# Performance work log

Measured on AMD Instinct MI355X. Metric: run time of the kernel, lower is better.

Reference implementation:

```python
import jax, jax.numpy as jnp
from jax import lax

D_MODEL = 1024
BATCH = 1
SEQ = 16384
DEPTH = 4

PLE_DIM = 256
SC_WIDTH = 512
SC_CONV = 3
GLA_HEADS = 4
GLA_DK = 64
GLA_DV = 128
GLA_GATE_RANK = 16
GLA_TAU = 16.0
GLA_CHUNK = 64
MLA_HEADS = 4
MLA_NOPE = 128
MLA_ROPE = 64
MLA_V = 128
MLA_Q_RANK = 256
MLA_KV_RANK = 128
ROPE_THETA = 10000.0
Q_BLOCK = 128
N_GROUPS = 8
EXPERTS_PER_GROUP = 8
N_EXPERTS = N_GROUPS * EXPERTS_PER_GROUP
TOP_K = 2
EXPERT_HIDDEN = 256
MOE_BLOCK = 128
DN_ALPHA = (2 * DEPTH) ** 0.25
DN_BETA = (8 * DEPTH) ** -0.25
LN_EPS = 1e-5
RMS_EPS = 1e-6

GLA_QK = GLA_HEADS * GLA_DK
GLA_VW = GLA_HEADS * GLA_DV
MLA_QK = MLA_NOPE + MLA_ROPE
MLA_VW = MLA_HEADS * MLA_V
IN_SPLIT_SIZES = (SC_WIDTH, SC_WIDTH, SC_WIDTH,
                  GLA_QK, GLA_QK, GLA_VW, GLA_GATE_RANK, GLA_VW,
                  MLA_Q_RANK, MLA_KV_RANK, MLA_ROPE,
                  D_MODEL, D_MODEL, D_MODEL)
IN_WIDTH = 3 * SC_WIDTH + 2 * GLA_QK + 2 * GLA_VW + GLA_GATE_RANK + MLA_Q_RANK + MLA_KV_RANK + MLA_ROPE + 3 * D_MODEL
BR_WIDTH = SC_WIDTH + GLA_VW + MLA_VW


def _split_points():
    pts, acc = [], 0
    for s in IN_SPLIT_SIZES[:-1]:
        acc += s
        pts.append(acc)
    return pts


def layer_norm(x, g, b):
    xf = x.astype(jnp.float32)
    mu = jnp.mean(xf, axis=-1, keepdims=True)
    xc = xf - mu
    var = jnp.mean(xc * xc, axis=-1, keepdims=True)
    return (xc * lax.rsqrt(var + LN_EPS) * g + b).astype(x.dtype)


def rms_norm(x, g):
    xf = x.astype(jnp.float32)
    return (xf * lax.rsqrt(jnp.mean(xf * xf, axis=-1, keepdims=True) + RMS_EPS) * g).astype(x.dtype)


def rope_tables(positions, dim):
    inv = 1.0 / (ROPE_THETA ** (jnp.arange(0, dim, 2, dtype=jnp.float32) / dim))
    ang = positions.astype(jnp.float32)[..., None] * inv
    return jnp.cos(ang), jnp.sin(ang)


def apply_rope(x, cos, sin):
    xf = x.astype(jnp.float32)
    x1, x2 = jnp.split(xf, 2, axis=-1)
    c, s = cos[:, :, None, :], sin[:, :, None, :]
    return jnp.concatenate([x1 * c - x2 * s, x1 * s + x2 * c], axis=-1).astype(x.dtype)


def short_gated_conv(b_gate, c_gate, xv, w_conv):
    u = c_gate * xv
    y = lax.conv_general_dilated(u, w_conv[:, None, :].astype(u.dtype), window_strides=(1,),
                                 padding=[(SC_CONV - 1, 0)],
                                 dimension_numbers=('NWC', 'WIO', 'NWC'),
                                 feature_group_count=u.shape[-1])
    return b_gate * y


def gla_chunked(q, k, v, log_a, r, norm_g):
    B, S, _ = q.shape
    C, N, H = GLA_CHUNK, S // GLA_CHUNK, GLA_HEADS
    f32 = jnp.float32
    qf = q.astype(f32).reshape(B, N, C, H, GLA_DK) * (GLA_DK ** -0.5)
    kf = k.astype(f32).reshape(B, N, C, H, GLA_DK)
    vf = v.astype(f32).reshape(B, N, C, H, GLA_DV)
    g = log_a.astype(f32).reshape(B, N, C, H, GLA_DK)
    b = jnp.cumsum(g, axis=2)
    b_last = b[:, :, -1]
    q_e = qf * jnp.exp(b)
    k_e = kf * jnp.exp(-b)
    k_t = kf * jnp.exp(b_last[:, :, None] - b)
    causal = jnp.tril(jnp.ones((C, C), dtype=bool))
    a = jnp.einsum('bnihd,bnjhd->bnhij', q_e, k_e)
    a = jnp.where(causal, a, 0.0)
    o_intra = jnp.einsum('bnhij,bnjhe->bnihe', a, vf)
    kv = jnp.einsum('bnjhd,bnjhe->bnhde', k_t, vf)
    decay = jnp.exp(b_last)

    def step(state, inp):
        kv_n, d_n = inp
        return d_n[..., None] * state + kv_n, state

    _, s_prev = lax.scan(step, jnp.zeros((B, H, GLA_DK, GLA_DV), f32),
                         (jnp.moveaxis(kv, 1, 0), jnp.moveaxis(decay, 1, 0)))
    s_prev = jnp.moveaxis(s_prev, 0, 1)
    o_inter = jnp.einsum('bnihd,bnhde->bnihe', q_e, s_prev)
    o = (o_intra + o_inter).reshape(B, S, H, GLA_DV)
    o = rms_norm(o, norm_g) * jax.nn.silu(r.astype(f32).reshape(B, S, H, GLA_DV))
    return o.reshape(B, S, GLA_VW).astype(v.dtype)


def causal_block_attention(q, k, v):
    B, S, H, Dh = q.shape
    nqb = S // Q_BLOCK
    scale = Dh ** -0.5
    qb = jnp.moveaxis(q.reshape(B, nqb, Q_BLOCK, H, Dh), 1, 0)
    k_pos = jnp.arange(S)

    def one_block(args):
        q_blk, blk = args
        s = jnp.einsum('bqhd,bkhd->bhqk', q_blk, k, preferred_element_type=jnp.float32) * scale
        q_pos = blk * Q_BLOCK + jnp.arange(Q_BLOCK)
        s = jnp.where(k_pos[None, :] <= q_pos[:, None], s, -jnp.inf)
        pr = jax.nn.softmax(s, axis=-1)
        return jnp.einsum('bhqk,bkhd->bqhd', pr.astype(v.dtype), v)

    out = lax.map(one_block, (qb, jnp.arange(nqb)))
    return jnp.moveaxis(out, 0, 1).reshape(B, S, H, v.shape[-1])


def mla(c_q, c_kv, k_rope_raw, q_norm_g, kv_norm_g, w_uq, w_ukv, cos, sin):
    B, S, _ = c_q.shape
    H = MLA_HEADS
    q = (rms_norm(c_q, q_norm_g) @ w_uq).reshape(B, S, H, MLA_QK)
    q_nope, q_rope = q[..., :MLA_NOPE], q[..., MLA_NOPE:]
    kv = (rms_norm(c_kv, kv_norm_g) @ w_ukv).reshape(B, S, H, MLA_NOPE + MLA_V)
    k_nope, v = kv[..., :MLA_NOPE], kv[..., MLA_NOPE:]
    q_rope = apply_rope(q_rope, cos, sin)
    k_rope = apply_rope(k_rope_raw[:, :, None, :], cos, sin)
    q = jnp.concatenate([q_nope, q_rope], axis=-1)
    k = jnp.concatenate([k_nope, jnp.broadcast_to(k_rope, (B, S, H, MLA_ROPE))], axis=-1)
    return causal_block_attention(q, k, v).reshape(B, S, MLA_VW)


def hier_moe(x, w_grp, b_grp, w_exp, b_exp, w_gate, w_up, w_down):
    B, S, D = x.shape
    T = B * S
    xt = x.reshape(T, D)
    grp_logits = (xt @ w_grp).astype(jnp.float32) + b_grp
    grp_prob = jax.nn.softmax(grp_logits, axis=-1)
    g_top = jnp.argmax(grp_logits, axis=-1)
    p_g = jnp.take_along_axis(grp_prob, g_top[:, None], axis=1)[:, 0]
    exp_logits = jnp.einsum('td,dge->tge', xt, w_exp).astype(jnp.float32) + b_exp
    sel = jnp.take_along_axis(exp_logits, g_top[:, None, None], axis=1)[:, 0]
    top_vals, top_idx = lax.top_k(sel, TOP_K)
    weights = p_g[:, None] * jax.nn.softmax(top_vals, axis=-1)
    expert_id = g_top[:, None] * EXPERTS_PER_GROUP + top_idx

    A = T * TOP_K
    flat_e = expert_id.reshape(A).astype(jnp.int32)
    order = jnp.argsort(flat_e)
    sorted_e = flat_e[order]
    counts = jnp.zeros((N_EXPERTS,), jnp.int32).at[flat_e].add(1)
    padded = (counts + MOE_BLOCK - 1) // MOE_BLOCK * MOE_BLOCK
    pad_end = jnp.cumsum(padded)
    pad_start = pad_end - padded
    start = jnp.cumsum(counts) - counts
    dest = pad_start[sorted_e] + jnp.arange(A, dtype=jnp.int32) - start[sorted_e]
    nb = -(-A // MOE_BLOCK) + N_EXPERTS
    row_token = jnp.full((nb * MOE_BLOCK,), T, jnp.int32).at[dest].set((order // TOP_K).astype(jnp.int32))
    block_expert = jnp.minimum(jnp.searchsorted(pad_end, jnp.arange(nb) * MOE_BLOCK, side='right'),
                               N_EXPERTS - 1)
    x_pad = jnp.concatenate([xt, jnp.zeros((1, D), xt.dtype)], axis=0)

    def run_block(args):
        tok, e = args
        xb = x_pad[tok]
        h = jax.nn.silu(xb @ w_gate[e]) * (xb @ w_up[e])
        return h @ w_down[e]

    y_rows = lax.map(run_block, (row_token.reshape(nb, MOE_BLOCK), block_expert))
    y_rows = y_rows.reshape(nb * MOE_BLOCK, D)
    y_assign = jnp.zeros((A, D), y_rows.dtype).at[order].set(y_rows[dest])
    y = jnp.sum(y_assign.reshape(T, TOP_K, D).astype(jnp.float32) * weights[..., None], axis=1)
    return y.reshape(B, S, D).astype(x.dtype)


def setup_inputs(seed: int = 0) -> dict:
    key = jax.random.key(seed)
    ks = iter(jax.random.split(key, 32))
    f32 = jnp.float32

    def nrm(shape, fan_in, scale=1.0):
        return jax.random.normal(next(ks), shape, f32) * (scale * fan_in ** -0.5)

    def gain(shape):
        return 1.0 + 0.02 * jax.random.normal(next(ks), shape, f32)

    def bias(shape):
        return 0.01 * jax.random.normal(next(ks), shape, f32)

    L = DEPTH
    return {
        "x": jax.random.normal(next(ks), (BATCH, SEQ, D_MODEL), f32),
        "p": jax.random.normal(next(ks), (DEPTH, BATCH, SEQ, PLE_DIM), f32),
        "positions": jnp.broadcast_to(jnp.arange(SEQ, dtype=jnp.int32)[None, :], (BATCH, SEQ)),
        "ln0_g": gain((D_MODEL,)),
        "ln0_b": bias((D_MODEL,)),
        "w_in": nrm((L, D_MODEL, IN_WIDTH), D_MODEL),
        "w_conv": nrm((L, SC_CONV, SC_WIDTH), SC_CONV),
        "w_gla_gate": nrm((L, GLA_GATE_RANK, GLA_QK), GLA_GATE_RANK),
        "b_gla_gate": bias((L, GLA_QK)),
        "gla_norm_g": gain((L, GLA_DV)),
        "mla_q_norm_g": gain((L, MLA_Q_RANK)),
        "mla_kv_norm_g": gain((L, MLA_KV_RANK)),
        "w_uq": nrm((L, MLA_Q_RANK, MLA_HEADS * MLA_QK), MLA_Q_RANK),
        "w_ukv": nrm((L, MLA_KV_RANK, MLA_HEADS * (MLA_NOPE + MLA_V)), MLA_KV_RANK),
        "w_br": nrm((L, BR_WIDTH, D_MODEL), SC_WIDTH, DN_BETA),
        "w_o": nrm((L, D_MODEL, D_MODEL), D_MODEL, DN_BETA),
        "ln1_g": gain((L, D_MODEL)),
        "ln1_b": bias((L, D_MODEL)),
        "w_grp": nrm((L, D_MODEL, N_GROUPS), D_MODEL),
        "b_grp": bias((L, N_GROUPS)),
        "w_exp": nrm((L, D_MODEL, N_GROUPS, EXPERTS_PER_GROUP), D_MODEL),
        "b_exp": bias((L, N_GROUPS, EXPERTS_PER_GROUP)),
        "w_gate": nrm((L, N_EXPERTS, D_MODEL, EXPERT_HIDDEN), D_MODEL),
        "w_up": nrm((L, N_EXPERTS, D_MODEL, EXPERT_HIDDEN), D_MODEL, DN_BETA),
        "w_down": nrm((L, N_EXPERTS, EXPERT_HIDDEN, D_MODEL), EXPERT_HIDDEN, DN_BETA),
        "ln2_g": gain((L, D_MODEL)),
        "ln2_b": bias((L, D_MODEL)),
        "w_ple_gate": nrm((L, D_MODEL, D_MODEL), D_MODEL),
        "b_ple_gate": bias((L, D_MODEL)),
        "w_ple_up": nrm((L, PLE_DIM, D_MODEL), PLE_DIM, DN_BETA),
        "ln3_g": gain((L, D_MODEL)),
        "ln3_b": bias((L, D_MODEL)),
    }


def reference(x, p, positions, ln0_g, ln0_b, w_in, w_conv, w_gla_gate, b_gla_gate, gla_norm_g,
              mla_q_norm_g, mla_kv_norm_g, w_uq, w_ukv, w_br, w_o, ln1_g, ln1_b,
              w_grp, b_grp, w_exp, b_exp, w_gate, w_up, w_down, ln2_g, ln2_b,
              w_ple_gate, b_ple_gate, w_ple_up, ln3_g, ln3_b):
    cos, sin = rope_tables(positions, MLA_ROPE)
    split_pts = _split_points()
    x = layer_norm(x, ln0_g, ln0_b)
    for i in range(DEPTH):
        h = x @ w_in[i]
        (a_b, a_c, a_x, gq, gk, gv, g_lr, g_r, c_q, c_kv, k_rope,
         gt_a, gt_b, gt_c) = jnp.split(h, split_pts, axis=-1)
        y_a = short_gated_conv(a_b, a_c, a_x, w_conv[i])
        log_a = jax.nn.log_sigmoid((g_lr @ w_gla_gate[i]).astype(jnp.float32) + b_gla_gate[i]) / GLA_TAU
        y_b = gla_chunked(gq, gk, gv, log_a, g_r, gla_norm_g[i])
# ... rest of the reference not shown
```

## Files before the change

kernel.hip:

```cpp
#include <hip/hip_runtime.h>
#include <hip/hip_bf16.h>
#include <stdint.h>

constexpr int T = 16384, D = 1024, DEPTH = 4, PLE = 256;
constexpr int NE = 64, EH = 256;
constexpr int INW = 6608;
constexpr int O_GV = 2048;
constexpr float DN_ALPHA = 1.681792830507429f;
constexpr int LCAP = 32768;
#define LAS __attribute__((address_space(3)))
typedef unsigned short bf16_t;
typedef short bf16x8 __attribute__((ext_vector_type(8)));
typedef float f32x4 __attribute__((ext_vector_type(4)));
typedef float f32x16 __attribute__((ext_vector_type(16)));
typedef unsigned u32x4 __attribute__((ext_vector_type(4)));
typedef unsigned u32x2 __attribute__((ext_vector_type(2)));
typedef float f32x2 __attribute__((ext_vector_type(2)));
constexpr int NBLK = 256, NTHR = 512;
constexpr int STAGE_BYTES = 131072, LDS_BYTES = 147456 + 512, XBW_OFF = 147456 + 256;
constexpr int HW = 6144;
constexpr int H_AB = 0, H_AC = 512, H_AX = 1024, H_GQ = 1536, H_GK = 1792, H_GR = 2048, H_CQ = 2560, H_CKV = 2816, H_KR = 2944, H_GLR = 3008, H_GTA = 3072, H_GTB = 4096, H_GTC = 5120;

__device__ __forceinline__ unsigned cvt_pk_bf16(float lo, float hi) { unsigned r; asm volatile("v_cvt_pk_bf16_f32 %0, %1, %2" : "=v"(r) : "v"(lo), "v"(hi)); return r; }
constexpr int WTAB_OFF = 147456;
__device__ __forceinline__ int tid_now() {
    const unsigned hw = (unsigned)__builtin_amdgcn_s_getreg((5 << 11) | 4) & 63u;
    extern __shared__ __attribute__((aligned(16))) unsigned char smem_tid[];
    const int w = __builtin_amdgcn_readfirstlane(*(volatile LAS int*)((LAS unsigned char*)smem_tid + WTAB_OFF + 4 * hw));
    int l = (int)__builtin_amdgcn_mbcnt_hi(~0u, __builtin_amdgcn_mbcnt_lo(~0u, 0u));
    asm volatile("" : "+v"(l));
    return w * 64 + l; }
__device__ __forceinline__ void tid_setup() {
    const unsigned hw = (unsigned)__builtin_amdgcn_s_getreg((5 << 11) | 4) & 63u;
    extern __shared__ __attribute__((aligned(16))) unsigned char smem_tid[];
    if ((threadIdx.x & 63) == 0) *(volatile LAS int*)((LAS unsigned char*)smem_tid + WTAB_OFF + 4 * hw) = (int)(threadIdx.x >> 6);
    __syncthreads(); }
__device__ __forceinline__ int sgpr_now(int v) { asm volatile("" : "+s"(v)); return v; }
__device__ __forceinline__ float shx(float v, int mask, int lane) { return __int_as_float(__builtin_amdgcn_ds_bpermute((lane ^ mask) << 2, __float_as_int(v))); }
__device__ __forceinline__ float frcp(float x) { return __builtin_amdgcn_rcpf(x); }
__device__ __forceinline__ float bf2f(bf16_t b) { return __uint_as_float(((unsigned)b) << 16); }
__device__ __forceinline__ float bflo(unsigned w) { return __uint_as_float(w << 16); }
__device__ __forceinline__ float bfhi(unsigned w) { return __uint_as_float(w & 0xffff0000u); }

namespace ge {
constexpr int BM = 256, BK = 64, HALF = 128, HTB = HALF * BK * 2;
__device__ __forceinline__ int lds_byte(int r, int c) { const int st = (r >> 4) * 2 + (c >> 5), rr = r & 15, cc = c & 31, ob = rr * 64 + cc * 2; return st * 1024 + (ob ^ (((ob >> 9) & 1) << 5)); }
__device__ __forceinline__ void stage_rc(int b, int& R, int& C) { const int st = b / 1024, sb = b % 1024, swz = sb ^ (((sb >> 9) & 1) << 5); R = (st >> 1) * 16 + swz / 64; C = (st & 1) * 32 + (swz % 64) / 2; }
__device__ __forceinline__ int perm32(int rho) { const int n = rho >> 4, i = rho & 15; return 8 * (i >> 2) + 4 * n + (i & 3); }
struct Unit { int pm, pn, g; };
typedef f32x4 Acc[2][2][4][2];
struct NoCarry { __device__ __forceinline__ bool carry(const struct Unit&) const { return false; } };

template <class Epi, class Sched, bool GATHER>
__device__ __forceinline__ void gemm_stream(LAS unsigned char* lds, const int K, const int lda, const int ldb, const Sched& S, const Epi& E) {
    const int tid = tid_now(), wid = __builtin_amdgcn_readfirstlane(tid >> 6), lane = tid & 63, wr = wid >> 2, wc = wid & 3, fr = lane & 15, fq = lane >> 4;
    const int nt = K / BK;
    Unit cur, nxt; int ui = 0;
    if (!S.next(0, cur)) return;
    unsigned voffA[2][2], nvoffA[2][2], voffB[2][2];
#pragma unroll
    for (int i = 0; i < 2; ++i) { int R, C; stage_rc(tid * 16 + i * 8192, R, C); const int Rb = (R & ~31) + perm32(R & 31);
        voffB[0][i] = (unsigned)(Rb * ldb + C) * 2u; voffB[1][i] = (unsigned)((Rb + 128) * ldb + C) * 2u;
        if constexpr (GATHER) { voffA[0][i] = (unsigned)(S.arow(cur, R) * lda + C) * 2u; voffA[1][i] = (unsigned)(S.arow(cur, R + 128) * lda + C) * 2u; }
        else { voffA[0][i] = (unsigned)(R * lda + C) * 2u; voffA[1][i] = (unsigned)((R + 128) * lda + C) * 2u; }
        nvoffA[0][i] = voffA[0][i]; nvoffA[1][i] = voffA[1][i]; }
    const size_t kstep = (size_t)(BK * 2);
    const unsigned ldsw = (unsigned)wid * 1024u;
    const int aoff = lds_byte(wr * 64 + fr, fq * 8), boff = lds_byte(wc * 32 + fr, fq * 8);
#define GE_SA(b, h) (((b) * 2 + (h)) * HTB)
#define GE_SB(b, h) ((4 + (b) * 2 + (h)) * HTB)
#define GE_STAGE(bufoff, gbase, voff) do { _Pragma("unroll") for (int _i = 0; _i < 2; ++_i) \
        __builtin_amdgcn_global_load_lds((const unsigned*)((const char*)(gbase) + (voff)[_i]), (LAS unsigned*)(lds + (bufoff) + ldsw + _i * 8192), 16, 0, 0); } while (0)
#define GE_LDA(dst, b, h) do { _Pragma("unroll") for (int m = 0; m < 4; ++m) _Pragma("unroll") for (int k = 0; k < 2; ++k) dst[m][k] = *(const LAS bf16x8*)(lds + GE_SA(b, h) + aoff + m * 2048 + k * 1024); } while (0)
#define GE_LDB(dst, b, h) do { _Pragma("unroll") for (int n = 0; n < 2; ++n) _Pragma("unroll") for (int k = 0; k < 2; ++k) dst[n][k] = *(const LAS bf16x8*)(lds + GE_SB(b, h) + boff + n * 2048 + k * 1024); } while (0)
#define GE_MMA(ai, bj, At, Bt) do { __builtin_amdgcn_s_setprio(1); _Pragma("unroll") for (int m = 0; m < 4; ++m) _Pragma("unroll") for (int n = 0; n < 2; ++n) _Pragma("unroll") for (int k = 0; k < 2; ++k) \
        acc[ai][bj][m][n] = __builtin_amdgcn_mfma_f32_16x16x32_bf16(Bt[n][k], At[m][k], acc[ai][bj][m][n], 0, 0, 0); __builtin_amdgcn_s_setprio(0); } while (0)
#define GE_WAIT_V(n) asm volatile("s_waitcnt vmcnt(" #n ")" ::: "memory")
#define GE_WAIT_L(n) asm volatile("s_waitcnt lgkmcnt(" #n ")" ::: "memory")
#define GE_BAR __builtin_amdgcn_s_barrier()
#define GE_SCHED __builtin_amdgcn_sched_barrier(0)
    Acc acc;
#pragma unroll
    for (int a = 0; a < 2; ++a)
#pragma unroll
        for (int b = 0; b < 2; ++b)
#pragma unroll
            for (int m = 0; m < 4; ++m)
#pragma unroll
                for (int n = 0; n < 2; ++n) acc[a][b][m][n] = (f32x4){0.f, 0.f, 0.f, 0.f};
    bf16x8 At[4][2], B0[2][2], B1[2][2];
    const char* cA = S.aptr(cur); const char* cB = S.bptr(cur);
    GE_STAGE(GE_SB(0, 0), cB, voffB[0]); GE_STAGE(GE_SA(0, 0), cA, voffA[0]); GE_STAGE(GE_SB(0, 1), cB, voffB[1]); GE_STAGE(GE_SA(0, 1), cA, voffA[1]);
    if (wr == 1) GE_BAR;
    GE_WAIT_V(4); GE_BAR;
    GE_STAGE(GE_SB(1, 0), cB + kstep, voffB[0]); GE_STAGE(GE_SA(1, 0), cA + kstep, voffA[0]); GE_STAGE(GE_SB(1, 1), cB + kstep, voffB[1]);
    GE_WAIT_V(6); GE_BAR;
    for (;;) {
        const bool has_next = S.next(ui + 1, nxt);
        const char* nA = has_next ? S.aptr(nxt) : cA; const char* nB = has_next ? S.bptr(nxt) : cB;
#pragma unroll 1
        for (int t = 0; t < nt; t += 2) {
            const bool last = (t == nt - 2);
            const char* a1 = cA + (size_t)(t + 1) * kstep;
            const char* a2 = last ? nA : cA + (size_t)(t + 2) * kstep; const char* b2 = last ? nB : cB + (size_t)(t + 2) * kstep;
            const char* a3 = a2 + kstep; const char* b3 = b2 + kstep;
            if constexpr (GATHER) { if (last && has_next) {
#pragma unroll
                for (int i = 0; i < 2; ++i) { int R, C; stage_rc(tid * 16 + i * 8192, R, C);
                    nvoffA[0][i] = (unsigned)(S.arow(nxt, R) * lda + C) * 2u; nvoffA[1][i] = (unsigned)(S.arow(nxt, R + 128) * lda + C) * 2u; } } }
            unsigned va2[2][2];
#pragma unroll
            for (int h = 0; h < 2; ++h)
#pragma unroll
                for (int i = 0; i < 2; ++i) va2[h][i] = (GATHER && last) ? nvoffA[h][i] : voffA[h][i];
            GE_LDB(B0, 0, 0); GE_SCHED; GE_LDA(At, 0, 0); GE_STAGE(GE_SA(1, 1), a1, voffA[1]);
            GE_WAIT_L(8); GE_BAR; GE_WAIT_L(0); GE_MMA(0, 0, At, B0); GE_BAR; GE_SCHED;
            GE_LDB(B1, 0, 1); GE_STAGE(GE_SB(0, 0), b2, voffB[0]);
            GE_BAR; GE_WAIT_L(0); GE_MMA(0, 1, At, B1); GE_BAR;
            GE_LDA(At, 0, 1); GE_STAGE(GE_SA(0, 0), a2, va2[0]);
            GE_BAR; GE_WAIT_L(0); GE_MMA(1, 0, At, B0); GE_BAR; GE_SCHED;
            GE_STAGE(GE_SB(0, 1), b2, voffB[1]);
            GE_WAIT_V(6); GE_BAR; GE_MMA(1, 1, At, B1); GE_BAR;
            GE_LDB(B0, 1, 0); GE_SCHED; GE_LDA(At, 1, 0); GE_STAGE(GE_SA(0, 1), a2, va2[1]);
            GE_WAIT_L(8); GE_BAR; GE_WAIT_L(0); GE_MMA(0, 0, At, B0); GE_BAR; GE_SCHED;
            GE_LDB(B1, 1, 1); GE_STAGE(GE_SB(1, 0), b3, voffB[0]);
            GE_BAR; GE_WAIT_L(0); GE_MMA(0, 1, At, B1); GE_BAR;
            GE_LDA(At, 1, 1); GE_STAGE(GE_SA(1, 0), a3, va2[0]);
            GE_BAR; GE_WAIT_L(0); GE_MMA(1, 0, At, B0); GE_BAR; GE_SCHED;
            GE_STAGE(GE_SB(1, 1), b3, voffB[1]);
            GE_WAIT_V(6); GE_BAR; GE_MMA(1, 1, At, B1); GE_BAR;
        }
        { int tz = tid; asm volatile("" : "+v"(tz));
          const int wid2 = tz >> 6, lane2 = tz & 63; E(acc, cur, wid2 >> 2, wid2 & 3, lane2 & 15, lane2 >> 4); }
        if (!has_next) break;
        if (!S.carry(cur)) {
#pragma unroll
        for (int a = 0; a < 2; ++a)
#pragma unroll
            for (int b = 0; b < 2; ++b)
#pragma unroll
                for (int m = 0; m < 4; ++m)
#pragma unroll
                    for (int n = 0; n < 2; ++n) acc[a][b][m][n] = (f32x4){0.f, 0.f, 0.f, 0.f}; }
        cur = nxt; cA = nA; cB = nB; ++ui;
        if (GATHER) {
#pragma unroll
            for (int h = 0; h < 2; ++h)
#pragma unroll
                for (int i = 0; i < 2; ++i) voffA[h][i] = nvoffA[h][i]; }
    }
    GE_WAIT_V(0);
    if (wr == 0) GE_BAR;
    GE_BAR;
#undef GE_SA
#undef GE_SB
#undef GE_STAGE
#undef GE_LDA
#undef GE_LDB
#undef GE_MMA
#undef GE_WAIT_V
#undef GE_WAIT_L
#undef GE_BAR
#undef GE_SCHED
}
__device__ __forceinline__ void tile_order(int L, int nM, int nN, int& pm, int& pn) {
    const int nwg = nM * nN; int wgid = L;
    { const int q = nwg / 8, r = nwg % 8, xcd = wgid % 8, off = wgid / 8; wgid = (xcd < r ? xcd * (q + 1) : r * (q + 1) + (xcd - r) * q) + off; }
    const int nig = 8 * nN, gid = wgid / nig, fm = gid * 8, gsz = (nM - fm) < 8 ? (nM - fm) : 8;
    pm = fm + ((wgid % nig) % gsz); pn = (wgid % nig) / gsz;
}
}
struct MapInMain { __device__ __forceinline__ int operator()(int s) const {
    if (s < 2048) return s;
    if (s < 2560) return 2576 + (s - 2048);
    if (s < 2816) return 3088 + (s - 2560);
    if (s < 2944) return 3344 + (s - 2816);
    if (s < 3008) return 3472 + (s - 2944);
    if (s < 3024) return 2560 + (s - 3008);
    if (s < 3072) return -1;
    return 3536 + (s - 3072); } };
struct MapOff { int off; __device__ __forceinline__ int operator()(int s) const { return off + s; } };struct MegaP {
    const float* w_in; bf16_t* Wb_in; bf16_t* Wb_gv; const bf16_t* Xb; bf16_t* Hp; bf16_t* GVt; float* ssq_q; float* ssq_kv;
};
struct SchedIn : ge::NoCarry {
    const char* Xb; const char* Wm; const char* Wg; int c, G, gv;
    __device__ __forceinline__ bool next(int i, ge::Unit& u) const {
        const int L = i * G + c;
// ... 503 lines not shown
            const float il = frcp(l);
            u32x2 o = {cvt_pk_bf16(acc[0] * il, acc[1] * il), cvt_pk_bf16(acc[2] * il, acc[3] * il)};
            *(u32x2*)(p.Ycb + orow[u] + ocol[u]) = o; } }
    }
}
struct P {
    const float *x, *pin; const int* pos;
    const float *ln0_g, *ln0_b, *w_in, *w_conv, *w_gg, *b_gg, *gla_ng, *qn_g, *kvn_g, *w_uq, *w_ukv, *w_br, *w_o, *ln1_g, *ln1_b, *w_grp, *b_grp, *w_exp, *b_exp,
                *w_gate, *w_up, *w_down, *ln2_g, *ln2_b, *w_pg, *b_pg, *w_pu, *ln3_g, *ln3_b;
    float* out;
    float *X, *Z, *cs, *sn, *ssq_q, *ssq_kv, *OI, *kvT, *decay, *MLpart, *ew;
    bf16_t *Db, *Xb, *Hp, *GVt, *Qb, *KnImg, *VtImg, *KrImg, *QE, *spT, *Yab, *Ybb, *Ycb, *Mgb, *Hbuf, *Ys, *Ub, *Pb;
    bf16_t *Wb_in, *Wb_gv, *Wb_uq, *Wb_uk, *Wb_uv, *Wb_br, *Wb_o, *Wb_gu, *Wb_d, *Wb_pg, *Wb_pu;
    int *cnt, *lists; unsigned* bar;
};
__device__ __forceinline__ MegaP mk_mega(const P& p) { MegaP m; m.w_in = p.w_in; m.Wb_in = p.Wb_in; m.Wb_gv = p.Wb_gv; m.Xb = p.Xb; m.Hp = p.Hp; m.GVt = p.GVt; m.ssq_q = p.ssq_q; m.ssq_kv = p.ssq_kv; return m; }
__device__ __forceinline__ MlaP mk_mla(const P& p) { MlaP q; q.w_uq = p.w_uq; q.w_ukv = p.w_ukv; q.qn_g = p.qn_g; q.kvn_g = p.kvn_g; q.Wb_uq = p.Wb_uq; q.Wb_uk = p.Wb_uk; q.Wb_uv = p.Wb_uv; q.Hp = p.Hp;
    q.ssq_q = p.ssq_q; q.ssq_kv = p.ssq_kv; q.cs = p.cs; q.sn = p.sn; q.Qb = p.Qb; q.KnImg = p.KnImg; q.VtImg = p.VtImg; q.KrImg = p.KrImg; q.Opart = p.Z; q.MLpart = p.MLpart; q.Yc = nullptr; return q; }
__device__ __forceinline__ GlaP mk_gla(const P& p, int layer) { GlaP g; g.Hp = p.Hp; g.GVt = p.GVt; g.wg = p.w_gg + layer * 16 * 256; g.bg = p.b_gg + layer * 256; g.ng = p.gla_ng + layer * 128; g.wconv = p.w_conv + layer * 3 * 512;
    g.QE = p.QE; g.OI = p.OI; g.kvT = p.kvT; g.decay = p.decay; g.spT = p.spT; g.Yab = p.Yab; g.Ybb = p.Ybb; g.Ycb = p.Ycb; g.Opart = p.Z; g.MLpart = p.MLpart; return g; }

struct CvJob { const float* W; bf16_t* Bt; const float* rs; int ldw, Ksrc, ldbt, n0, k0, kind, aux; };
struct MapId { __device__ __forceinline__ int operator()(int s) const { return s; } };
__device__ __forceinline__ int cv_map(int kind, int aux, int n) {
    if (kind == 0) return MapInMain{}(n);
    if (kind == 1) return aux + n;
    if (kind == 2) return MapQ{}(n);
    if (kind == 3) return MapKV{aux}(n);
    return n; }
__device__ __forceinline__ int cv_omap(int kind, int aux, int n) { return kind == 4 ? (n >> 7) * 256 + aux * 128 + (n & 127) : n; }
__device__ __forceinline__ bool cv_job(const P& p, int layer, int t, CvJob& j) {
    constexpr int S0 = 384, S1 = S0 + 32, S2 = S1 + 12, S3 = S2 + 8, S4 = S3 + 8, S5 = S4 + 96, S6 = S5 + 64, S7 = S6 + 64, S8 = S7 + 16, S9 = S8 + 1024, S10 = S9 + 1024, S11 = S10 + 1024;
    if (t >= S11) return false;
    j.rs = nullptr; j.aux = 0; j.kind = 5;
    if (t < S0) { j.W = p.w_in + (size_t)layer * D * INW; j.ldw = INW; j.Ksrc = D; j.Bt = p.Wb_in; j.ldbt = D; j.n0 = (t >> 2) * 64; j.k0 = (t & 3) * 256; j.kind = 0; }
    else if (t < S1) { const int u = t - S0; j.W = p.w_in + (size_t)layer * D * INW; j.ldw = INW; j.Ksrc = D; j.Bt = p.Wb_gv; j.ldbt = D; j.n0 = (u >> 2) * 64; j.k0 = (u & 3) * 256; j.kind = 1; j.aux = O_GV; }
    else if (t < S2) { const int u = t - S1; j.W = p.w_uq + (size_t)layer * 256 * 768; j.ldw = 768; j.Ksrc = 256; j.Bt = p.Wb_uq; j.ldbt = 256; j.n0 = u * 64; j.k0 = 0; j.kind = 2; j.rs = p.qn_g + layer * 256; }
    else if (t < S3) { const int u = t - S2; j.W = p.w_ukv + (size_t)layer * 128 * 1024; j.ldw = 1024; j.Ksrc = 128; j.Bt = p.Wb_uk; j.ldbt = 256; j.n0 = u * 64; j.k0 = 0; j.kind = 3; j.aux = 0; j.rs = p.kvn_g + layer * 128; }
    else if (t < S4) { const int u = t - S3; j.W = p.w_ukv + (size_t)layer * 128 * 1024; j.ldw = 1024; j.Ksrc = 128; j.Bt = p.Wb_uv; j.ldbt = 256; j.n0 = u * 64; j.k0 = 0; j.kind = 3; j.aux = 128; j.rs = p.kvn_g + layer * 128; }
    else if (t < S5) { const int u = t - S4, br = u >> 5, v = u & 31; j.W = p.w_br + (size_t)layer * 1536 * D + (size_t)br * 512 * D; j.ldw = D; j.Ksrc = 512; j.Bt = p.Wb_br + (size_t)br * 1024 * 512; j.ldbt = 512; j.n0 = (v >> 1) * 64; j.k0 = (v & 1) * 256; }
    else if (t < S6) { const int u = t - S5; j.W = p.w_o + (size_t)layer * D * D; j.ldw = D; j.Ksrc = D; j.Bt = p.Wb_o; j.ldbt = D; j.n0 = (u >> 2) * 64; j.k0 = (u & 3) * 256; }
    else if (t < S7) { const int u = t - S6; j.W = p.w_pg + (size_t)layer * D * D; j.ldw = D; j.Ksrc = D; j.Bt = p.Wb_pg; j.ldbt = D; j.n0 = (u >> 2) * 64; j.k0 = (u & 3) * 256; }
    else if (t < S8) { const int u = t - S7; j.W = p.w_pu + (size_t)layer * PLE * D; j.ldw = D; j.Ksrc = PLE; j.Bt = p.Wb_pu; j.ldbt = PLE; j.n0 = u * 64; j.k0 = 0; }
    else if (t < S9) { const int u = t - S8, e = u >> 4, v = u & 15; j.W = p.w_gate + ((size_t)layer * NE + e) * D * EH; j.ldw = EH; j.Ksrc = D; j.Bt = p.Wb_gu + (size_t)e * 512 * D; j.ldbt = D; j.n0 = (v >> 2) * 64; j.k0 = (v & 3) * 256; j.kind = 4; j.aux = 0; }
    else if (t < S10) { const int u = t - S9, e = u >> 4, v = u & 15; j.W = p.w_up + ((size_t)layer * NE + e) * D * EH; j.ldw = EH; j.Ksrc = D; j.Bt = p.Wb_gu + (size_t)e * 512 * D; j.ldbt = D; j.n0 = (v >> 2) * 64; j.k0 = (v & 3) * 256; j.kind = 4; j.aux = 1; }
    else { const int u = t - S10, e = u >> 4, v = u & 15; j.W = p.w_down + ((size_t)layer * NE + e) * EH * D; j.ldw = D; j.Ksrc = EH; j.Bt = p.Wb_d + (size_t)e * D * EH; j.ldbt = EH; j.n0 = v * 64; j.k0 = 0; }
    return true; }
__device__ __forceinline__ void cv_load(const CvJob& j, int tid, f32x4 (&v)[8]) {
    const int n4 = tid & 15, kr = tid >> 4; const int col = cv_map(j.kind, j.aux, j.n0 + 4 * n4);
#pragma unroll
    for (int r = 0; r < 8; ++r) { const int k = j.k0 + kr + 32 * r; v[r] = (f32x4){0.f, 0.f, 0.f, 0.f};
        if (col >= 0 && k < j.Ksrc) { v[r] = *(const f32x4*)(j.W + (size_t)k * j.ldw + col); if (j.rs) v[r] = v[r] * j.rs[k]; } }
}
__device__ __forceinline__ void ph_convert(LAS unsigned char* ldsl, const P& p, int layer) {
    LAS float* tile = (LAS float*)ldsl;
    const int tid = tid_now(), c = sgpr_now((int)blockIdx.x), G = gridDim.x;
    CvJob cur, nxt; f32x4 v[8], w[8];
    bool have = cv_job(p, layer, c, cur);
    if (have) cv_load(cur, tid, v);
    for (int t = c; have; t += G) {
        const bool hn = cv_job(p, layer, t + G, nxt);
        if (hn) cv_load(nxt, tid, w);
        __syncthreads();
        { const int n4 = tid & 15, kr = tid >> 4;
#pragma unroll
          for (int r = 0; r < 8; ++r) { LAS float* d = tile + (kr + 32 * r) * 65 + 4 * n4; d[0] = v[r][0]; d[1] = v[r][1]; d[2] = v[r][2]; d[3] = v[r][3]; } }
        __syncthreads();
        { const int kk = (tid & 127) * 2, nn = tid >> 7;
#pragma unroll
          for (int r = 0; r < 16; ++r) { const int n = nn + 4 * r;
              *(unsigned*)(cur.Bt + (size_t)cv_omap(cur.kind, cur.aux, cur.n0 + n) * cur.ldbt + cur.k0 + kk) = cvt_pk_bf16(tile[kk * 65 + n], tile[(kk + 1) * 65 + n]); } }
        have = hn; cur = nxt;
#pragma unroll
        for (int r = 0; r < 8; ++r) v[r] = w[r];
    }
    __syncthreads();
}

__device__ __forceinline__ float wsum(float v, int lane) {
#pragma unroll
    for (int o = 32; o > 0; o >>= 1) v += shx(v, o, lane);
    return v; }
template <int MODE>
__device__ __forceinline__ void ph_rows(const P& p, int layer) {
    const int lane = tid_now() & 63, gw = blockIdx.x * 8 + (tid_now() >> 6), nw = gridDim.x * 8;
    const float* gp = MODE == 0 ? p.ln0_g : MODE == 1 ? p.ln1_g + layer * D : MODE == 2 ? p.ln2_g + layer * D : p.ln3_g + layer * D;
    const float* bp = MODE == 0 ? p.ln0_b : MODE == 1 ? p.ln1_b + layer * D : MODE == 2 ? p.ln2_b + layer * D : p.ln3_b + layer * D;
    f32x4 gg[4], bb[4];
#pragma unroll
    for (int i = 0; i < 4; ++i) { gg[i] = *(const f32x4*)(gp + 256 * i + 4 * lane); bb[i] = *(const f32x4*)(bp + 256 * i + 4 * lane); }
    const float* in = MODE == 0 ? p.x : p.X;
    float* outf = (MODE == 3 && layer == DEPTH - 1) ? p.out : p.X;
    for (int row = gw; row < T; row += nw) {
        f32x4 v[4];
#pragma unroll
        for (int i = 0; i < 4; ++i) {
            if constexpr (MODE == 2 || MODE == 3) {
                const u32x2 xx = *(const u32x2*)(p.Xb + (size_t)row * D + 256 * i + 4 * lane); v[i] = (f32x4){bflo(xx[0]), bfhi(xx[0]), bflo(xx[1]), bfhi(xx[1])}; }
            else v[i] = *(const f32x4*)(in + (size_t)row * D + 256 * i + 4 * lane); }
        if constexpr (MODE == 3) {
#pragma unroll
            for (int i = 0; i < 4; ++i) { const u32x2 dd = *(const u32x2*)(p.Db + (size_t)row * D + 256 * i + 4 * lane);
                v[i][0] = DN_ALPHA * v[i][0] + bflo(dd[0]); v[i][1] = DN_ALPHA * v[i][1] + bfhi(dd[0]); v[i][2] = DN_ALPHA * v[i][2] + bflo(dd[1]); v[i][3] = DN_ALPHA * v[i][3] + bfhi(dd[1]); } }
        if constexpr (MODE == 2) { const float w0 = p.ew[2 * row], w1 = p.ew[2 * row + 1];
#pragma unroll
            for (int i = 0; i < 4; ++i) { const u32x2 y0 = *(const u32x2*)(p.Ys + (size_t)(2 * row) * D + 256 * i + 4 * lane), y1 = *(const u32x2*)(p.Ys + (size_t)(2 * row + 1) * D + 256 * i + 4 * lane);
                v[i][0] = DN_ALPHA * v[i][0] + (w0 * bflo(y0[0]) + w1 * bflo(y1[0])); v[i][1] = DN_ALPHA * v[i][1] + (w0 * bfhi(y0[0]) + w1 * bfhi(y1[0]));
                v[i][2] = DN_ALPHA * v[i][2] + (w0 * bflo(y0[1]) + w1 * bflo(y1[1])); v[i][3] = DN_ALPHA * v[i][3] + (w0 * bfhi(y0[1]) + w1 * bfhi(y1[1])); } }
        float s = 0.f;
#pragma unroll
        for (int i = 0; i < 4; ++i) s += (v[i][0] + v[i][1]) + (v[i][2] + v[i][3]);
        const float mu = wsum(s, lane) * (1.f / D);
        float q = 0.f;
#pragma unroll
// ... 350 lines not shown
        const unsigned old = xb_add(&bar[XB_XSUB(b.x)], 1u);
        const unsigned gen = old / nloc;
        if (old + 1u == (gen + 1u) * nloc) {
            __builtin_amdgcn_fence(__ATOMIC_RELEASE, "agent");
            asm volatile("s_waitcnt vmcnt(0)" ::: "memory");
            const unsigned og = xb_add(&bar[XB_TOP], 1u);
            const unsigned tg = og / nx;
            if (og + 1u == (tg + 1u) * nx) xb_add(&bar[XB_TOPGEN], 1u);
            else XB_SPIN(xb_ld(&bar[XB_TOPGEN]) == tg, bar);
            __builtin_amdgcn_fence(__ATOMIC_ACQUIRE, "agent");
            xb_add(&bar[XB_XGEN(b.x)], 1u);
            asm volatile("s_waitcnt vmcnt(0)" ::: "memory");
        } else {
            XB_SPIN(xb_ld(&bar[XB_XGEN(b.x)]) == gen, bar);
            __builtin_amdgcn_fence(__ATOMIC_ACQUIRE, "agent");
            asm volatile("s_waitcnt vmcnt(0)" ::: "memory");
        }
    }
    __syncthreads();
}

enum { PH_PRO = 0, PH_CONV, PH_IN, PH_PREP_Q, PH_PREP_K, PH_PREP_V, PH_PREP_G, PH_ATT, PH_FIN, PH_BR, PH_WO, PH_LN1, PH_M1, PH_M2, PH_LN2, PH_PLE, PH_LN3 };
template <int PH> __global__ __launch_bounds__(NTHR, 2) void k_ph(P p, int layer) {
    extern __shared__ __attribute__((aligned(16))) unsigned char smem[];
    LAS unsigned char* lds = (LAS unsigned char*)smem;
    tid_setup();
    const int c = blockIdx.x, G = gridDim.x;
    if constexpr (PH == PH_PRO) ph_prologue(p);
    if constexpr (PH == PH_CONV) ph_convert(lds, p, layer);
    if constexpr (PH == PH_IN) { const MegaP m = mk_mega(p); SchedIn S{{}, (const char*)m.Xb, (const char*)m.Wb_in, (const char*)m.Wb_gv, c, G, 0}; EpiIn<2> E{m.Hp, m.GVt, m.ssq_q, m.ssq_kv}; ge::gemm_stream<EpiIn<2>, SchedIn, false>(lds, D, D, D, S, E); }
    if constexpr (PH == PH_PREP_Q) { const MlaP q = mk_mla(p); SchedMla<0> S{{}, (const char*)(q.Hp + H_CQ), (const char*)q.Wb_uq, c, G}; EpiMla<0> E{q}; ge::gemm_stream<EpiMla<0>, SchedMla<0>, false>(lds, 256, HW, 256, S, E); }
    if constexpr (PH == PH_PREP_K) { const MlaP q = mk_mla(p); SchedMla<1> S{{}, (const char*)(q.Hp + H_CKV), (const char*)q.Wb_uk, (c + 64) % G, G}; EpiMla<1> E{q}; ge::gemm_stream<EpiMla<1>, SchedMla<1>, false>(lds, 256, HW, 256, S, E); }
    if constexpr (PH == PH_PREP_V) { const MlaP q = mk_mla(p); SchedMla<2> S{{}, (const char*)q.Wb_uv, (const char*)(q.Hp + H_CKV), (c + 192) % G, G}; EpiMla<2> E{q}; ge::gemm_stream<EpiMla<2>, SchedMla<2>, false>(lds, 256, 256, HW, S, E); }
    if constexpr (PH == PH_PREP_G) { { const MegaP m = mk_mega(p); SchedIn S{{}, (const char*)m.Xb, (const char*)m.Wb_in, (const char*)m.Wb_gv, (c + 128) % G, G, 1}; EpiIn<0> E{m.Hp, m.GVt, m.ssq_q, m.ssq_kv}; ge::gemm_stream<EpiIn<0>, SchedIn, false>(lds, D, D, D, S, E); } const MlaP q = mk_mla(p); kr_phase(q, c * NTHR + tid_now(), G * NTHR); const GlaP g = mk_gla(p, layer); gla_g1(lds, g, c, G); }
    if constexpr (PH == PH_ATT) { const GlaP g = mk_gla(p, layer); gla_g2(lds, g, c); const MlaP q = mk_mla(p); attn_phase(lds, q, c); }
    if constexpr (PH == PH_FIN) { const GlaP g = mk_gla(p, layer); gla_g3(lds, g, c, G); conv_phase(g, c * NTHR + tid_now(), G * NTHR); attn_combine_bf16(g, c * NTHR + tid_now(), G * NTHR); }
    if constexpr (PH == PH_BR) { SchedBr S{(const char*)p.Yab, (const char*)p.Ybb, (const char*)p.Ycb, (const char*)p.Wb_br, c, G}; EpiBr E{p.Hp, p.Mgb}; ge::gemm_stream<EpiBr, SchedBr, false>(lds, 512, 512, 512, S, E); }
    if constexpr (PH == PH_WO) { SchedT4 S{{}, (const char*)p.Mgb, (const char*)p.Wb_o, 256 * D * 2, 256 * D * 2, c, G}; EpiRes E{p.Db}; ge::gemm_stream<EpiRes, SchedT4, false>(lds, D, D, D, S, E); }
    if constexpr (PH == PH_LN1) ph_ln1_router(p, layer);
    if constexpr (PH == PH_M1) { moe_table(lds, p.cnt + layer * 64); LAS int* te = (LAS int*)(lds + 131072);
        SchedM1 S{{}, (const char*)p.Xb, (const char*)p.Wb_gu, p.lists, te, c, G}; EpiM1 E{p.Hbuf}; ge::gemm_stream<EpiM1, SchedM1, true>(lds, D, D, D, S, E); }
    if constexpr (PH == PH_M2) { moe_table(lds, p.cnt + layer * 64); LAS int* te = (LAS int*)(lds + 131072);
        SchedM2 S{{}, (const char*)p.Hbuf, (const char*)p.Wb_d, te, c, G}; EpiM2 E{p.Ys, p.lists, te}; ge::gemm_stream<EpiM2, SchedM2, false>(lds, EH, EH, EH, S, E); }
    if constexpr (PH == PH_LN2) ph_rows<2>(p, layer);
    if constexpr (PH == PH_PLE) {
        { SchedT4 S{{}, (const char*)(p.Pb + (size_t)layer * T * PLE), (const char*)p.Wb_pu, 256 * PLE * 2, 256 * PLE * 2, c, G}; EpiU E{p.Ub}; ge::gemm_stream<EpiU, SchedT4, false>(lds, PLE, PLE, PLE, S, E); }
        { SchedT4 S{{}, (const char*)p.Xb, (const char*)p.Wb_pg, 256 * D * 2, 256 * D * 2, c, G}; EpiPle E{p.Db, p.Ub, p.b_pg + layer * D}; ge::gemm_stream<EpiPle, SchedT4, false>(lds, D, D, D, S, E); } }
    if constexpr (PH == PH_LN3) ph_rows<3>(p, layer);
}


typedef const P __attribute__((address_space(4))) CP;
__device__ __forceinline__ P load_params() { CP* q = (CP*)__builtin_amdgcn_kernarg_segment_ptr(); asm volatile("" : "+s"(q)); return *(const P*)q; }
#define GRID_BAR() do { XcdBarrier b_; b_.bar = load_params().bar; b_.x = xb_xcc_id(); b_.st = xbw; xcd_barrier(b_); } while (0)
__global__ __launch_bounds__(NTHR, 2) void k_mega(P p_arg) {
    extern __shared__ __attribute__((aligned(16))) unsigned char smem[];
    LAS unsigned char* lds = (LAS unsigned char*)smem;
    const int G = NBLK;
#define c sgpr_now((int)blockIdx.x)
    volatile LAS unsigned* xbw = (volatile LAS unsigned*)(lds + XBW_OFF);
    tid_setup();
    if (tid_now() < 4) xbw[tid_now()] = 0u;
    __syncthreads();
    (void)xcd_barrier_post(p_arg.bar, xbw);
    { const P p = load_params(); ph_prologue(p); }
    { const P p = load_params(); ph_convert(lds, p, 0); }
    GRID_BAR();
    for (int layer = 0; layer < DEPTH; ++layer) {
        { const P p = load_params(); const MegaP m = mk_mega(p); SchedIn S{{}, (const char*)m.Xb, (const char*)m.Wb_in, (const char*)m.Wb_gv, c, G, 0}; EpiIn<2> E{m.Hp, m.GVt, m.ssq_q, m.ssq_kv}; ge::gemm_stream<EpiIn<2>, SchedIn, false>(lds, D, D, D, S, E); }
        GRID_BAR();
        { const P p = load_params(); const MlaP q = mk_mla(p);
          { SchedMla<0> S{{}, (const char*)(q.Hp + H_CQ), (const char*)q.Wb_uq, (c >= 128 ? c - 128 : c < 64 ? c + 128 : -1), 256}; EpiMla<0> E{q}; ge::gemm_stream<EpiMla<0>, SchedMla<0>, false>(lds, 256, HW, 256, S, E); }
          { SchedMla<1> S{{}, (const char*)(q.Hp + H_CKV), (const char*)q.Wb_uk, (c >= 128 ? c - 128 : -1), 128}; EpiMla<1> E{q}; ge::gemm_stream<EpiMla<1>, SchedMla<1>, false>(lds, 256, HW, 256, S, E); }
          { SchedMla<2> S{{}, (const char*)q.Wb_uv, (const char*)(q.Hp + H_CKV), (c >= 128 ? c - 128 : -1), 128}; EpiMla<2> E{q}; ge::gemm_stream<EpiMla<2>, SchedMla<2>, false>(lds, 256, 256, HW, S, E); }
          { const MegaP m = mk_mega(p); SchedIn S{{}, (const char*)m.Xb, (const char*)m.Wb_in, (const char*)m.Wb_gv, c, G, 1}; EpiIn<0> E{m.Hp, m.GVt, m.ssq_q, m.ssq_kv}; ge::gemm_stream<EpiIn<0>, SchedIn, false>(lds, D, D, D, S, E); }
          kr_phase(q, c * NTHR + tid_now(), G * NTHR);
          const GlaP g = mk_gla(p, layer); gla_g1(lds, g, c, G); }
        GRID_BAR();
        { const P p = load_params(); const GlaP g = mk_gla(p, layer); gla_g2(lds, g, c); const MlaP q = mk_mla(p); attn_phase(lds, q, c); }
        GRID_BAR();
        { const P p = load_params(); const GlaP g = mk_gla(p, layer); gla_g3(lds, g, c, G); conv_phase(g, c * NTHR + tid_now(), G * NTHR); attn_combine_bf16(g, c * NTHR + tid_now(), G * NTHR); }
        GRID_BAR();
        { const P p = load_params(); SchedBr S{(const char*)p.Yab, (const char*)p.Ybb, (const char*)p.Ycb, (const char*)p.Wb_br, c, G}; EpiBr E{p.Hp, p.Mgb}; ge::gemm_stream<EpiBr, SchedBr, false>(lds, 512, 512, 512, S, E); }
        GRID_BAR();
        { const P p = load_params(); SchedT4 S{{}, (const char*)p.Mgb, (const char*)p.Wb_o, 256 * D * 2, 256 * D * 2, c, G}; EpiRes E{p.Db}; ge::gemm_stream<EpiRes, SchedT4, false>(lds, D, D, D, S, E); }
        GRID_BAR();
        { const P p = load_params(); ph_ln1_router(p, layer); }
        GRID_BAR();
        { const P p = load_params(); moe_table(lds, p.cnt + layer * 64); LAS int* te = (LAS int*)(lds + 131072);
          SchedM1 S{{}, (const char*)p.Xb, (const char*)p.Wb_gu, p.lists, te, c, G}; EpiM1 E{p.Hbuf}; ge::gemm_stream<EpiM1, SchedM1, true>(lds, D, D, D, S, E);
          const int extra = max(0, 2 * te[576] - NBLK), cu = c - extra;
          SchedT4 SU{{}, (const char*)(p.Pb + (size_t)layer * T * PLE), (const char*)p.Wb_pu, 256 * PLE * 2, 256 * PLE * 2, cu >= 0 ? cu : 256, NBLK - extra}; EpiU EU{p.Ub};
          ge::gemm_stream<EpiU, SchedT4, false>(lds, PLE, PLE, PLE, SU, EU); }
        GRID_BAR();
        { const P p = load_params(); LAS int* te = (LAS int*)(lds + 131072);
          SchedM2 S{{}, (const char*)p.Hbuf, (const char*)p.Wb_d, te, c, G}; EpiM2 E{p.Ys, p.lists, te}; ge::gemm_stream<EpiM2, SchedM2, false>(lds, EH, EH, EH, S, E); }
        GRID_BAR();
        { const P p = load_params(); ph_rows<2>(p, layer); }
        GRID_BAR();
        { const P p = load_params(); SchedT4 S{{}, (const char*)p.Xb, (const char*)p.Wb_pg, 256 * D * 2, 256 * D * 2, c, G}; EpiPle E{p.Db, p.Ub, p.b_pg + layer * D}; ge::gemm_stream<EpiPle, SchedT4, false>(lds, D, D, D, S, E); }
        GRID_BAR();
        { const P p = load_params(); ph_rows<3>(p, layer); }
        if (layer + 1 < DEPTH) { { const P p = load_params(); ph_convert(lds, p, layer + 1); } GRID_BAR(); }
    }
#undef c
}

template <int PH> static void launch_ph(const P& p, int layer, hipStream_t st) {
    static bool set = false;
    if (!set) { (void)hipFuncSetAttribute((const void*)k_ph<PH>, hipFuncAttributeMaxDynamicSharedMemorySize, LDS_BYTES); set = true; }
    hipLaunchKernelGGL((k_ph<PH>), dim3(NBLK), dim3(NTHR), LDS_BYTES, st, p, layer);
}
extern "C" void kernel_launch(void* const* d_in, const int* in_sizes, int n_in, void* d_out, int out_size, void* d_ws, size_t ws_size, hipStream_t st) {
    (void)in_sizes; (void)n_in; (void)out_size;
    P p{};
    p.x = (const float*)d_in[0]; p.pin = (const float*)d_in[1]; p.pos = (const int*)d_in[2]; p.ln0_g = (const float*)d_in[3]; p.ln0_b = (const float*)d_in[4];
    p.w_in = (const float*)d_in[5]; p.w_conv = (const float*)d_in[6]; p.w_gg = (const float*)d_in[7]; p.b_gg = (const float*)d_in[8]; p.gla_ng = (const float*)d_in[9];
    p.qn_g = (const float*)d_in[10]; p.kvn_g = (const float*)d_in[11]; p.w_uq = (const float*)d_in[12]; p.w_ukv = (const float*)d_in[13]; p.w_br = (const float*)d_in[14]; p.w_o = (const float*)d_in[15];
    p.ln1_g = (const float*)d_in[16]; p.ln1_b = (const float*)d_in[17]; p.w_grp = (const float*)d_in[18]; p.b_grp = (const float*)d_in[19]; p.w_exp = (const float*)d_in[20]; p.b_exp = (const float*)d_in[21];
    p.w_gate = (const float*)d_in[22]; p.w_up = (const float*)d_in[23]; p.w_down = (const float*)d_in[24]; p.ln2_g = (const float*)d_in[25]; p.ln2_b = (const float*)d_in[26];
    p.w_pg = (const float*)d_in[27]; p.b_pg = (const float*)d_in[28]; p.w_pu = (const float*)d_in[29]; p.ln3_g = (const float*)d_in[30]; p.ln3_b = (const float*)d_in[31];
    p.out = (float*)d_out;
// ... 33 lines not shown
```

Before: 5.700 ms.

## Interleave MoE expert weight conversion into input-projection GEMM via hook

Restricts the standalone weight-conversion phase to the dense jobs and moves conversion of the MoE expert weights (gate/up/down, f32 to bf16 transposed) into a hook called between output tiles of the first input-projection GEMM of each layer. Blocks are staggered by index so that conversion bursts land at different tile boundaries. The intent is to hide the bandwidth-heavy expert-weight conversion behind compute-bound GEMM work instead of running it as a serialized phase. The hook holds large register arrays (6x8 f32x4), which raises register pressure and may cost occupancy. It also assumes each block reaches enough tile iterations for both hook calls to fire, otherwise some expert tiles are never converted.

```diff
diff --git a/kernel.hip b/kernel.hip
--- a/kernel.hip
+++ b/kernel.hip
@@ -51,8 +51,9 @@
 typedef f32x4 Acc[2][2][4][2];
 struct NoCarry { __device__ __forceinline__ bool carry(const struct Unit&) const { return false; } };
 
-template <class Epi, class Sched, bool GATHER>
-__device__ __forceinline__ void gemm_stream(LAS unsigned char* lds, const int K, const int lda, const int ldb, const Sched& S, const Epi& E) {
+struct NoHook { __device__ __forceinline__ void operator()(int) const {} };
+template <class Epi, class Sched, bool GATHER, class Hook = NoHook>
+__device__ __forceinline__ void gemm_stream(LAS unsigned char* lds, const int K, const int lda, const int ldb, const Sched& S, const Epi& E, const Hook& H = Hook{}) {
     const int tid = tid_now(), wid = __builtin_amdgcn_readfirstlane(tid >> 6), lane = tid & 63, wr = wid >> 2, wc = wid & 3, fr = lane & 15, fq = lane >> 4;
     const int nt = K / BK;
     Unit cur, nxt; int ui = 0;
@@ -133,6 +134,7 @@
         { int tz = tid; asm volatile("" : "+v"(tz));
           const int wid2 = tz >> 6, lane2 = tz & 63; E(acc, cur, wid2 >> 2, wid2 & 3, lane2 & 15, lane2 >> 4); }
         if (!has_next) break;
+        H(ui);
         if (!S.carry(cur)) {
 #pragma unroll
         for (int a = 0; a < 2; ++a)
@@ -742,14 +744,15 @@
     for (int r = 0; r < 8; ++r) { const int k = j.k0 + kr + 32 * r; v[r] = (f32x4){0.f, 0.f, 0.f, 0.f};
         if (col >= 0 && k < j.Ksrc) { v[r] = *(const f32x4*)(j.W + (size_t)k * j.ldw + col); if (j.rs) v[r] = v[r] * j.rs[k]; } }
 }
+constexpr int CV_DENSE = 684, CV_MOE = 3072;
 __device__ __forceinline__ void ph_convert(LAS unsigned char* ldsl, const P& p, int layer) {
     LAS float* tile = (LAS float*)ldsl;
     const int tid = tid_now(), c = sgpr_now((int)blockIdx.x), G = gridDim.x;
     CvJob cur, nxt; f32x4 v[8], w[8];
-    bool have = cv_job(p, layer, c, cur);
+    bool have = c < CV_DENSE && cv_job(p, layer, c, cur);
     if (have) cv_load(cur, tid, v);
     for (int t = c; have; t += G) {
-        const bool hn = cv_job(p, layer, t + G, nxt);
+        const bool hn = t + G < CV_DENSE && cv_job(p, layer, t + G, nxt);
         if (hn) cv_load(nxt, tid, w);
         __syncthreads();
         { const int n4 = tid & 15, kr = tid >> 4;
@@ -1206,6 +1209,31 @@
 
 typedef const P __attribute__((address_space(4))) CP;
 __device__ __forceinline__ P load_params() { CP* q = (CP*)__builtin_amdgcn_kernarg_segment_ptr(); asm volatile("" : "+s"(q)); return *(const P*)q; }
+struct CvTile { const float* src; bf16_t* dst; int ldw, ldbt; };
+__device__ __forceinline__ CvTile cv_moe_tile(const P& p, int layer, int m, int tid) {
+    const int seg = m >> 10, u = m & 1023, e = u >> 4, v = u & 15;
+    const int w = tid >> 6, lane = tid & 63, nh = w & 1, kq = w >> 1, n4 = lane & 7, kg = lane >> 3;
+    CvTile t;
+    if (seg < 2) { const int n = (v >> 2) * 64 + nh * 32 + n4 * 4, k = (v & 3) * 256 + kq * 64 + kg * 8, on = (n >> 7) * 256 + seg * 128 + (n & 127);
+        t.ldw = EH; t.ldbt = D; t.src = (seg == 0 ? p.w_gate : p.w_up) + ((size_t)layer * NE + e) * D * EH + (size_t)k * EH + n; t.dst = p.Wb_gu + (size_t)e * 512 * D + (size_t)on * D + k; }
+    else { const int n = v * 64 + nh * 32 + n4 * 4, k = kq * 64 + kg * 8;
+        t.ldw = D; t.ldbt = EH; t.src = p.w_down + ((size_t)layer * NE + e) * EH * D + (size_t)k * D + n; t.dst = p.Wb_d + (size_t)e * D * EH + (size_t)n * EH + k; }
+    return t; }
+struct CvHook { int layer;
+    __device__ __forceinline__ void run(int h) const {
+        const P p = load_params(); const int tid = tid_now(), c = sgpr_now((int)blockIdx.x);
+        f32x4 a[6][8];
+#pragma unroll
+        for (int j = 0; j < 6; ++j) { const CvTile t = cv_moe_tile(p, layer, (6 * h + j) * NBLK + c, tid);
+#pragma unroll
+            for (int r = 0; r < 8; ++r) a[j][r] = __builtin_nontemporal_load((const f32x4*)(t.src + (size_t)r * t.ldw)); }
+#pragma unroll
+        for (int j = 0; j < 6; ++j) { const CvTile t = cv_moe_tile(p, layer, (6 * h + j) * NBLK + c, tid);
+#pragma unroll
+            for (int q = 0; q < 4; ++q) { const u32x4 o = {cvt_pk_bf16(a[j][0][q], a[j][1][q]), cvt_pk_bf16(a[j][2][q], a[j][3][q]), cvt_pk_bf16(a[j][4][q], a[j][5][q]), cvt_pk_bf16(a[j][6][q], a[j][7][q])};
+                __builtin_nontemporal_store(o, (u32x4*)(t.dst + (size_t)q * t.ldbt)); } } }
+    __device__ __forceinline__ void operator()(int ui) const { const int k = (sgpr_now((int)blockIdx.x) >> 4) % 3; if (ui == k - 1) run(0); else if (ui == k + 2) run(1); }
+};
 #define GRID_BAR() do { XcdBarrier b_; b_.bar = load_params().bar; b_.x = xb_xcc_id(); b_.st = xbw; xcd_barrier(b_); } while (0)
 __global__ __launch_bounds__(NTHR, 2) void k_mega(P p_arg) {
     extern __shared__ __attribute__((aligned(16))) unsigned char smem[];
@@ -1221,7 +1249,7 @@
     { const P p = load_params(); ph_convert(lds, p, 0); }
     GRID_BAR();
     for (int layer = 0; layer < DEPTH; ++layer) {
-        { const P p = load_params(); const MegaP m = mk_mega(p); SchedIn S{{}, (const char*)m.Xb, (const char*)m.Wb_in, (const char*)m.Wb_gv, c, G, 0}; EpiIn<2> E{m.Hp, m.GVt, m.ssq_q, m.ssq_kv}; ge::gemm_stream<EpiIn<2>, SchedIn, false>(lds, D, D, D, S, E); }
+        { const P p = load_params(); const MegaP m = mk_mega(p); SchedIn S{{}, (const char*)m.Xb, (const char*)m.Wb_in, (const char*)m.Wb_gv, c, G, 0}; EpiIn<2> E{m.Hp, m.GVt, m.ssq_q, m.ssq_kv}; const CvHook Hk{layer}; Hk(-1); ge::gemm_stream<EpiIn<2>, SchedIn, false, CvHook>(lds, D, D, D, S, E, Hk); }
         GRID_BAR();
         { const P p = load_params(); const MlaP q = mk_mla(p);
           { SchedMla<0> S{{}, (const char*)(q.Hp + H_CQ), (const char*)q.Wb_uq, (c >= 128 ? c - 128 : c < 64 ? c + 128 : -1), 256}; EpiMla<0> E{q}; ge::gemm_stream<EpiMla<0>, SchedMla<0>, false>(lds, 256, HW, 256, S, E); }
```

New measurement: 5.587 ms. 1.02x faster.
